# Kernel tuning notes

Hardware: AMD Instinct MI355X
Metric: run time of the kernel (lower is better)

Reference implementation:

```python
"""One inference step of a 1-layer hybrid streaming encoder (Griffin-style parallel branches).

Layer (per layer l < DEPTH):
  xn = RMSNorm(x)
  [x_rnn | x_pool | gate_logits] = xn @ w_in        (one combined input projection)
  branch A: causal depthwise conv (width 4) -> RG-LRU (block-diagonal gates, per-token scan)
  branch B: multi-scale causal trailing-mean pooling (windows 2,4,8,16 on 4 channel groups),
            minus the token, per-group linear map, per-channel scale
  merged = sigmoid(g_A) * (A @ w_br_lru) + sigmoid(g_B) * (B @ w_br_pool)
  x = x + merged @ w_out
  x = x + ConvFFN(RMSNorm(x))    (up-projection -> causal depthwise conv width 3 -> GeGLU -> down)
final RMSNorm.

Inputs:
  x_prompt (BATCH, SEQ, D_MODEL)           first SEQ frames of new streams (positions 0..SEQ-1)
  x_sample (DEC_BATCH, DEC_SEQ, D_MODEL)   next frames of running streams (positions PAST_LEN..)
  state_lru_h    (DEPTH, DEC_BATCH, D_RNN)                 RG-LRU hidden state
  state_lru_conv (DEPTH, DEC_BATCH, LRU_CONV-1, D_RNN)     last 3 RG-LRU conv input rows
  state_pool     (DEPTH, DEC_BATCH, POOL_HIST, D_POOL)     last 15 pooling input rows
  state_ffn_conv (DEPTH, DEC_BATCH, FFN_CONV-1, 2*D_FF)    last 2 up-projected FFN rows
  followed by the weights (leading DEPTH axis per layer, norm_final shared).
Output tuple:
  (y_prompt (BATCH, SEQ, D_MODEL), y_sample (DEC_BATCH, DEC_SEQ, D_MODEL),
   new_lru_h_prompt (DEPTH, BATCH, D_RNN), new_lru_conv_prompt (DEPTH, BATCH, 3, D_RNN),
   new_pool_prompt (DEPTH, BATCH, 15, D_POOL), new_ffn_conv_prompt (DEPTH, BATCH, 2, 2*D_FF),
   new_lru_h_sample (DEPTH, DEC_BATCH, D_RNN), new_lru_conv_sample (DEPTH, DEC_BATCH, 3, D_RNN),
   new_pool_sample (DEPTH, DEC_BATCH, 15, D_POOL), new_ffn_conv_sample (DEPTH, DEC_BATCH, 2, 2*D_FF))
"""
import jax, jax.numpy as jnp
from jax import lax

D_MODEL = 1024
BATCH = 8
SEQ = 4096
DEPTH = 1
DEC_BATCH = 16
DEC_SEQ = 16
PAST_LEN = 2048

D_RNN = D_MODEL
N_LRU_BLOCKS = 16
LRU_BLOCK = D_RNN // N_LRU_BLOCKS
LRU_CONV = 4
LRU_C = 8.0
D_POOL = D_MODEL
POOL_WINDOWS = (2, 4, 8, 16)
N_POOL_GROUPS = len(POOL_WINDOWS)
POOL_GROUP = D_POOL // N_POOL_GROUPS
POOL_HIST = max(POOL_WINDOWS) - 1
N_BRANCH = 2
D_IN = D_RNN + D_POOL + N_BRANCH * D_MODEL
D_FF = 3 * D_MODEL
FFN_CONV = 3
EPS = 1e-6


def rmsnorm(x, g):
    xf = x.astype(jnp.float32)
    y = xf * lax.rsqrt(jnp.mean(xf * xf, axis=-1, keepdims=True) + EPS)
    return (y * g.astype(jnp.float32)).astype(x.dtype)


def causal_dwconv(x, prev, w, b):
    width = w.shape[0]
    t_len = x.shape[1]
    buf = jnp.concatenate([prev.astype(x.dtype), x], axis=1)
    y = buf[:, 0:t_len] * w[0]
    for k in range(1, width):
        y = y + buf[:, k:k + t_len] * w[k]
    return y + b, buf[:, -(width - 1):]


def rg_lru(u, h0, w_a, b_a, w_x, b_x, lam):
    bsz, t_len, _ = u.shape
    ub = u.reshape(bsz, t_len, N_LRU_BLOCKS, LRU_BLOCK)
    r = jax.nn.sigmoid(jnp.einsum('btnc,ncd->btnd', ub, w_a).reshape(bsz, t_len, D_RNN) + b_a)
    i = jax.nn.sigmoid(jnp.einsum('btnc,ncd->btnd', ub, w_x).reshape(bsz, t_len, D_RNN) + b_x)
    log_a = (-LRU_C * r.astype(jnp.float32)) * jax.nn.softplus(-lam.astype(jnp.float32))
    a = jnp.exp(log_a)
    mult = jnp.sqrt(-jnp.expm1(2.0 * log_a))
    b = mult * (i * u).astype(jnp.float32)
    b = b.at[:, 0].add(a[:, 0] * h0.astype(jnp.float32))

    def combine(left, right):
        a1, b1 = left
        a2, b2 = right
        return a1 * a2, a2 * b1 + b2

    _, h = lax.associative_scan(combine, (a, b), axis=1)
    return h.astype(u.dtype), h[:, -1]


def multiscale_pool(p, prev, offset, w_pool, scale):
    bsz, t_len, _ = p.shape
    buf = jnp.concatenate([prev.astype(p.dtype), p], axis=1)
    buf_f = buf.astype(jnp.float32)
    cs = jnp.concatenate([jnp.zeros((bsz, 1, D_POOL), jnp.float32), jnp.cumsum(buf_f, axis=1)], axis=1)
    end = cs[:, POOL_HIST + 1:]
    pos = offset + jnp.arange(t_len)
    outs = []
    for g, w in enumerate(POOL_WINDOWS):
        sl = slice(g * POOL_GROUP, (g + 1) * POOL_GROUP)
        start = POOL_HIST + 1 - w
        s = end[..., sl] - cs[:, start:start + t_len, sl]
        cnt = jnp.minimum(pos + 1, w).astype(jnp.float32)[None, :, None]
        outs.append(s / cnt)
    pooled = (jnp.concatenate(outs, axis=-1) - p.astype(jnp.float32)).astype(p.dtype)
    pooled = pooled.reshape(bsz, t_len, N_POOL_GROUPS, POOL_GROUP)
    y = jnp.einsum('btgc,gcd->btgd', pooled, w_pool).reshape(bsz, t_len, D_POOL) * scale
    return y, buf[:, -POOL_HIST:]


def conv_ffn(xn, prev, w_up, w_conv, b_conv, w_down):
    h = xn @ w_up
    h, new_buf = causal_dwconv(h, prev, w_conv, b_conv)
    g, v = h[..., :D_FF], h[..., D_FF:]
    return (jax.nn.gelu(g) * v) @ w_down, new_buf


def trunk_layer(x, h0, lru_buf, pool_buf, ffn_buf, offset,
                norm_mix, w_in, conv_lru_w, conv_lru_b, w_ra, b_ra, w_ix, b_ix, lru_lambda,
                w_pool, pool_scale, w_br_lru, w_br_pool, w_out,
                norm_ffn, w_up, conv_ffn_w, conv_ffn_b, w_down):
    bsz, t_len, _ = x.shape
    xn = rmsnorm(x, norm_mix)
    z = xn @ w_in
    x_rnn = z[..., :D_RNN]
    x_pool = z[..., D_RNN:D_RNN + D_POOL]
    gate_logits = z[..., D_RNN + D_POOL:].reshape(bsz, t_len, N_BRANCH, D_MODEL)
    u, new_lru_buf = causal_dwconv(x_rnn, lru_buf, conv_lru_w, conv_lru_b)
    h, h_last = rg_lru(u, h0, w_ra, b_ra, w_ix, b_ix, lru_lambda)
    pp, new_pool_buf = multiscale_pool(x_pool, pool_buf, offset, w_pool, pool_scale)
    gates = jax.nn.sigmoid(gate_logits)
    merged = gates[:, :, 0] * (h @ w_br_lru) + gates[:, :, 1] * (pp @ w_br_pool)
    x = x + merged @ w_out
    f, new_ffn_buf = conv_ffn(rmsnorm(x, norm_ffn), ffn_buf, w_up, conv_ffn_w, conv_ffn_b, w_down)
    x = x + f
    return x, h_last, new_lru_buf, new_pool_buf, new_ffn_buf


def run_stack(x, st_h, st_lru, st_pool, st_ffn, offset, layer_w, norm_final):
    hs, lrus, pools, ffns = [], [], [], []
    for l in range(DEPTH):
        x, h_last, lb, pb, fb = trunk_layer(x, st_h[l], st_lru[l], st_pool[l], st_ffn[l], offset,
                                           *[w[l] for w in layer_w])
        hs.append(h_last)
        lrus.append(lb)
        pools.append(pb)
        ffns.append(fb)
    return (rmsnorm(x, norm_final), jnp.stack(hs), jnp.stack(lrus), jnp.stack(pools), jnp.stack(ffns))


def setup_inputs(seed: int = 0) -> dict:
    key = jax.random.key(seed)
    ks = jax.random.split(key, 32)

    def nrm(k, shape, scale):
        return jax.random.normal(k, shape, jnp.float32) * scale

    u_lam = jax.random.uniform(ks[12], (DEPTH, D_RNN), jnp.float32, 0.9, 0.999)
    return {
        'x_prompt': nrm(ks[0], (BATCH, SEQ, D_MODEL), 1.0),
        'x_sample': nrm(ks[1], (DEC_BATCH, DEC_SEQ, D_MODEL), 1.0),
        'state_lru_h': nrm(ks[2], (DEPTH, DEC_BATCH, D_RNN), 0.5),
        'state_lru_conv': nrm(ks[3], (DEPTH, DEC_BATCH, LRU_CONV - 1, D_RNN), 1.0),
        'state_pool': nrm(ks[4], (DEPTH, DEC_BATCH, POOL_HIST, D_POOL), 1.0),
        'state_ffn_conv': nrm(ks[5], (DEPTH, DEC_BATCH, FFN_CONV - 1, 2 * D_FF), 1.0),
        'norm_mix': 1.0 + nrm(ks[6], (DEPTH, D_MODEL), 0.02),
        'w_in': nrm(ks[7], (DEPTH, D_MODEL, D_IN), D_MODEL ** -0.5),
        'conv_lru_w': nrm(ks[8], (DEPTH, LRU_CONV, D_RNN), 0.5),
        'conv_lru_b': nrm(ks[9], (DEPTH, D_RNN), 0.02),
        'w_ra': nrm(ks[10], (DEPTH, N_LRU_BLOCKS, LRU_BLOCK, LRU_BLOCK), LRU_BLOCK ** -0.5),
        'b_ra': nrm(ks[11], (DEPTH, D_RNN), 0.02),
        'w_ix': nrm(ks[13], (DEPTH, N_LRU_BLOCKS, LRU_BLOCK, LRU_BLOCK), LRU_BLOCK ** -0.5),
        'b_ix': nrm(ks[14], (DEPTH, D_RNN), 0.02),
        'lru_lambda': jnp.log(u_lam) - jnp.log1p(-u_lam),
        'w_pool': nrm(ks[15], (DEPTH, N_POOL_GROUPS, POOL_GROUP, POOL_GROUP), POOL_GROUP ** -0.5),
        'pool_scale': 1.0 + nrm(ks[16], (DEPTH, D_POOL), 0.02),
        'w_br_lru': nrm(ks[17], (DEPTH, D_RNN, D_MODEL), D_RNN ** -0.5),
        'w_br_pool': nrm(ks[18], (DEPTH, D_POOL, D_MODEL), D_POOL ** -0.5),
        'w_out': nrm(ks[19], (DEPTH, D_MODEL, D_MODEL), D_MODEL ** -0.5),
        'norm_ffn': 1.0 + nrm(ks[20], (DEPTH, D_MODEL), 0.02),
        'w_up': nrm(ks[21], (DEPTH, D_MODEL, 2 * D_FF), D_MODEL ** -0.5),
        'conv_ffn_w': nrm(ks[22], (DEPTH, FFN_CONV, 2 * D_FF), 0.5),
        'conv_ffn_b': nrm(ks[23], (DEPTH, 2 * D_FF), 0.02),
        'w_down': nrm(ks[24], (DEPTH, D_FF, D_MODEL), D_FF ** -0.5),
        'norm_final': 1.0 + nrm(ks[25], (D_MODEL,), 0.02),
    }


def reference(x_prompt, x_sample, state_lru_h, state_lru_conv, state_pool, state_ffn_conv,
              norm_mix, w_in, conv_lru_w, conv_lru_b, w_ra, b_ra, w_ix, b_ix, lru_lambda,
              w_pool, pool_scale, w_br_lru, w_br_pool, w_out,
              norm_ffn, w_up, conv_ffn_w, conv_ffn_b, w_down, norm_final):
    layer_w = (norm_mix, w_in, conv_lru_w, conv_lru_b, w_ra, b_ra, w_ix, b_ix, lru_lambda,
               w_pool, pool_scale, w_br_lru, w_br_pool, w_out,
               norm_ffn, w_up, conv_ffn_w, conv_ffn_b, w_down)
    dt = x_prompt.dtype
    p_h0 = jnp.zeros((DEPTH, BATCH, D_RNN), jnp.float32)
    p_lru0 = jnp.zeros((DEPTH, BATCH, LRU_CONV - 1, D_RNN), dt)
    p_pool0 = jnp.zeros((DEPTH, BATCH, POOL_HIST, D_POOL), dt)
    p_ffn0 = jnp.zeros((DEPTH, BATCH, FFN_CONV - 1, 2 * D_FF), dt)
    y_prompt, p_h, p_lru, p_pool, p_ffn = run_stack(x_prompt, p_h0, p_lru0, p_pool0, p_ffn0, 0,
                                                    layer_w, norm_final)
    y_sample, s_h, s_lru, s_pool, s_ffn = run_stack(x_sample, state_lru_h, state_lru_conv, state_pool,
                                                    state_ffn_conv, PAST_LEN, layer_w, norm_final)
    return (y_prompt, y_sample, p_h, p_lru, p_pool, p_ffn, s_h, s_lru, s_pool, s_ffn)
```

## Files before the change

kernel.hip:

```cpp
#include <hip/hip_runtime.h>
#include <cstdio>
#include <cstdint>
#define MK_ONE_LAUNCH 1
namespace pg8 {
#define PG8_LAS __attribute__((address_space(3)))
typedef unsigned short bf16_t;
typedef short bf16x8 __attribute__((ext_vector_type(8)));
typedef float f32x4 __attribute__((ext_vector_type(4)));
typedef unsigned u32x4 __attribute__((ext_vector_type(4)));
typedef unsigned u32x2 __attribute__((ext_vector_type(2)));
constexpr int BM = 256, BK = 64, HALF = 128, HTB = HALF * BK * 2  , STAGE_BYTES = 8 * HTB, NXCD = 8, WGM = 8;

__host__ __device__ __forceinline__ int lds_byte(int r, int c) { const int st = (r >> 4) * 2 + (c >> 5), rr = r & 15, cc = c & 31, ob = rr * 64 + cc * 2; return st * 1024 + (ob ^ (((ob >> 9) & 1) << 5)); }
__host__ __device__ __forceinline__ void stage_rc(int b, int& R, int& C) { const int st = b / 1024, sb = b % 1024, swz = sb ^ (((sb >> 9) & 1) << 5); R = (st >> 1) * 16 + swz / 64; C = (st & 1) * 32 + (swz % 64) / 2; }
__host__ __device__ __forceinline__ int perm32(int rho) { const int n = rho >> 4, i = rho & 15; return 8 * (i >> 2) + 4 * n + (i & 3); }
__host__ __device__ __forceinline__ int amap_row(int R) { return 128 * (R >> 6) + 8 * (R & 15) + ((R >> 4) & 3); }

struct Unit { int pm, pn; };
struct Gemm { const bf16_t* A; const bf16_t* Bt; int K, lda, ldb; };

struct StaticOrder {
    int nM, nN, nwg, G, c;
    __host__ __device__ void init(int M, int N, int G_, int c_) { nM = M / BM; nN = N / BM; nwg = nM * nN; G = G_; c = c_; }
    __host__ __device__ bool next(int i, Unit& u) const {
// ... 199 lines not shown
}
}
constexpr int NWAVES = 8;
constexpr int DM = 1024, NBATCH = 8, SEQ = 4096, SBATCH = 16, SSEQ = 16, PAST = 2048;
constexpr int MP = NBATCH * SEQ, MS = SBATCH * SSEQ, M = MP + MS, NTILE = M / 256, STILE = MP / 256;
constexpr int DIN = 4096, DFF = 3072, DUP = 6144;
constexpr float EPS = 1e-6f;
constexpr size_t OFF_Y = 0, OFF_HP = (size_t)M * DM, OFF_LCP = OFF_HP + NBATCH * DM, OFF_PLP = OFF_LCP + NBATCH * 3 * DM, OFF_FCP = OFF_PLP + NBATCH * 15 * DM,
                 OFF_HS = OFF_FCP + NBATCH * 2 * DUP, OFF_LCS = OFF_HS + SBATCH * DM, OFF_PLS = OFF_LCS + SBATCH * 3 * DM, OFF_FCS = OFF_PLS + SBATCH * 15 * DM,
                 OUT_TOTAL = OFF_FCS + SBATCH * 2 * DUP;
constexpr size_t MiB = 1u << 20;
constexpr size_t WS_CTL = 0, CTL_ZERO_BYTES = 64 * 1024;
constexpr size_t WS_WIN = 1 * MiB, WS_WCAT = 9 * MiB, WS_WOUT = 13 * MiB, WS_WUP = 15 * MiB, WS_WDN = 27 * MiB, WS_WG = 33 * MiB;
constexpr size_t WS_SSQ = 33 * MiB + 512 * 1024, WS_SSQ2 = 37 * MiB + 768 * 1024, WS_SUMM = WS_SSQ;
static_assert(WS_SSQ + (size_t)M * 128 <= WS_SSQ2 && WS_SSQ2 + (size_t)M * 128 <= 42 * MiB, "ssq map");
constexpr size_t WS_R0 = 42 * MiB, WS_R1 = 107 * MiB, WS_R2 = 236 * MiB, WS_R3 = 365 * MiB, WS_WBP = 494 * MiB, WS_WPOOL = 496 * MiB, WS_END = 497 * MiB;
static_assert((size_t)M * DM * 2 <= WS_R1 - WS_R0 && (size_t)M * 2048 * 2 <= WS_R2 - WS_R1 && (size_t)M * 2048 * 2 <= WS_R3 - WS_R2 && (size_t)M * 2048 * 2 <= WS_END - WS_R3 && (size_t)M * DFF * 2 <= WS_END - WS_R2, "ws map");
constexpr int CW_BAR = 1024, CW_PANEL = 8192;
constexpr int RING_BYTES = 131072;
constexpr int MISC_OFF = RING_BYTES, RS_OFF = RING_BYTES + 512, EDGE_START_OFF = RS_OFF + 4096, EDGE_MID_OFF = EDGE_START_OFF + 2048, EDGE_PREV_OFF = EDGE_MID_OFF + 2048;
constexpr int LDS_BYTES = 147456;
static_assert(EDGE_PREV_OFF + 2048 <= LDS_BYTES, "LDS map");

#define GAS __attribute__((address_space(1)))
#define LAS __attribute__((address_space(3)))
typedef unsigned short bf16;
typedef unsigned v4u __attribute__((ext_vector_type(4)));
typedef unsigned v2u __attribute__((ext_vector_type(2)));
typedef float f32x4 __attribute__((ext_vector_type(4)));
typedef short bf16x8 __attribute__((ext_vector_type(8)));
#define LDS_WAIT() asm volatile("s_waitcnt lgkmcnt(0)" ::: "memory")
#define VM_WAIT() asm volatile("s_waitcnt vmcnt(0)" ::: "memory")
__device__ __forceinline__ unsigned f2bf(float f) { unsigned u = __builtin_bit_cast(unsigned, f); return (u + 0x7fffu + ((u >> 16) & 1u)) >> 16; }
__device__ __forceinline__ unsigned pk2(float lo, float hi) { return f2bf(lo) | (f2bf(hi) << 16); }
__device__ __forceinline__ float bflo(unsigned w) { return __builtin_bit_cast(float, w << 16); }
__device__ __forceinline__ float bfhi(unsigned w) { return __builtin_bit_cast(float, w & 0xffff0000u); }
__device__ __forceinline__ float sigmoidf_fast(float x) { return __builtin_amdgcn_rcpf(1.0f + __builtin_amdgcn_exp2f(-1.4426950408889634f * x)); }
__device__ __forceinline__ float gelu_tanh(float g) { const float z = g * (1.0f + 0.044715f * g * g); return g * __builtin_amdgcn_rcpf(1.0f + __builtin_amdgcn_exp2f(-2.302208198f * z)); }
__device__ __forceinline__ float wave_sum(float v) {
#pragma unroll
    for (int o = 1; o < 64; o <<= 1) v += __shfl_xor(v, o);
    return v;
}

#define XB_TMO      128
#define XB_XCNT(j)  (256  + 64 * (j))
#define XB_XSUB(j)  (1280 + 64 * (j))
#define XB_XGEN(j)  (2304 + 64 * (j))
#define XB_TOP      3328
#define XB_TOPGEN   3392
#define XCD_BAR_WORDS 3456
#define XB_SPIN_CAP (1u << 20)
static_assert((CW_BAR + XCD_BAR_WORDS) <= CW_PANEL && (CW_PANEL + 32 * 132) * 4 <= (int)CTL_ZERO_BYTES, "control words inside the memset region");
// ... 193 lines not shown
struct EpiW {
    static constexpr bool PERM = true, AMAP = false, MID = false;
    bf16* O;
    template <int NA, int NB> __device__ __forceinline__ void run(f32x4 (&acc)[NA][NB][4][2], const Unit& u, int rowoff, int coloff, int wr, int wc, int fr, int fq) const {
        const int row0 = u.pm * 256 + rowoff + wr * 64 + fr, col0 = u.pn * 256 + coloff + wc * 32 + 8 * fq;
#pragma unroll
        for (int ai = 0; ai < NA; ++ai)
#pragma unroll
            for (int m = 0; m < 4; ++m)
#pragma unroll
                for (int bj = 0; bj < NB; ++bj) { const f32x4 v0 = acc[ai][bj][m][0], v1 = acc[ai][bj][m][1];
                    v4u w; w.x = pg8::cvt_pk_bf16(v0[0], v0[1]); w.y = pg8::cvt_pk_bf16(v0[2], v0[3]); w.z = pg8::cvt_pk_bf16(v1[0], v1[1]); w.w = pg8::cvt_pk_bf16(v1[2], v1[3]);
                    *(v4u*)(O + (size_t)(row0 + ai * 128 + m * 16) * 2048 + col0 + bj * 128) = w; }
    }
};
struct EpiUpS {
    static constexpr bool PERM = true, AMAP = false, MID = false;
    bf16* ACT; const float* cw; const float* cb; const float* stf; float* ofs; const float* SSQ;
    template <int NA, int NB> __device__ __forceinline__ void run(f32x4 (&acc)[NA][NB][4][2], const Unit& u, int rowoff, int coloff, int wr, int wc, int fr, int fq) const {
        static_assert(NA == 1 && NB == 2, "sample FFN epilogue works on half sub-units");
        int pn_ = u.pn, ro_ = rowoff, fr_ = fr, fq_ = fq, wr_ = wr, wc_ = wc; asm volatile("" : "+s"(pn_), "+s"(ro_), "+v"(fr_), "+v"(fq_), "+s"(wr_), "+s"(wc_));
        const int cbase = 32 * wc_ + 8 * fq_, gcol = 128 * pn_ + cbase;
#pragma unroll
        for (int m = 0; m < 4; ++m) {
            asm volatile("" ::: "memory");
            const int lrow = ro_ + wr_ * 64 + m * 16 + fr_, seq = lrow >> 4; const size_t row = (size_t)MP + lrow;
            const float rs = row_rs(SSQ, row);
            unsigned pk[4];
#pragma unroll
            for (int n = 0; n < 2; ++n) { f32x4 gc;
// ... 6 lines not shown
                    if (fr_ < 2) { const f32x4 s1 = *(const f32x4*)(stf + (size_t)(seq * 2 + 1) * DUP + oc); if (fr_ == 0) { hm1 = s1; hm2 = *(const f32x4*)(stf + (size_t)(seq * 2 + 0) * DUP + oc); } else hm2 = s1; }
                    if (fr_ >= 14) *(f32x4*)(ofs + (size_t)(seq * 2 + (fr_ - 14)) * DUP + oc) = h;
                    const f32x4 c = bb + w0 * hm2 + w1 * hm1 + w2 * h;
                    if (bj == 0) gc = c;
                    else { f32x4 a;
#pragma unroll
                        for (int e = 0; e < 4; ++e) a[e] = gelu_tanh(gc[e]) * c[e];
                        pk[2 * n] = pg8::cvt_pk_bf16(a[0], a[1]); pk[2 * n + 1] = pg8::cvt_pk_bf16(a[2], a[3]); } } }
            v4u w; w.x = pk[0]; w.y = pk[1]; w.z = pk[2]; w.w = pk[3];
            *(v4u*)(ACT + row * DFF + gcol) = w;
        }
    }
};
struct EpiUp {
    static constexpr bool PERM = true, AMAP = true, MID = false;
    bf16* ACT; const float* cw; const float* cb; const float* stf; float* ofp; float* ofs; LAS unsigned char* lx; int pm0;
    template <int NA, int NB> __device__ __forceinline__ void run(f32x4 (&acc)[NA][NB][4][2], const Unit& u, int, int, int wr, int wc, int fr, int fq) const {
        int pm_ = u.pm, pn_ = u.pn, fr_ = fr, fq_ = fq; asm volatile("" : "+s"(pm_), "+s"(pn_), "+v"(fr_), "+v"(fq_));
        const bool samp = (pm_ == STILE); const int j = pm_ - pm0;
        const LAS float* RS = (const LAS float*)(lx + RS_OFF) + j * 256 + 128 * wr + 8 * fr_;
        const f32x4 rsa = *(const LAS f32x4*)RS, rsb = *(const LAS f32x4*)(RS + 4);
        const float rs[8] = {rsa[0], rsa[1], rsa[2], rsa[3], rsb[0], rsb[1], rsb[2], rsb[3]};
        const int cbase = 32 * wc + 8 * fq_, gcol = 128 * pn_ + cbase;
        const LAS float* Ein = (const LAS float*)(lx + (wr == 0 ? (j == 0 ? EDGE_START_OFF : EDGE_PREV_OFF) : EDGE_MID_OFF));
        LAS float* Eout = (LAS float*)(lx + (wr == 0 ? EDGE_MID_OFF : EDGE_PREV_OFF));
        const int seq = samp ? (8 * wr + (fr_ >> 1)) : (pm_ >> 4);
        const bool lastp = (!samp) && ((pm_ & 15) == 15) && wr == 1 && fr_ == 15;
        bf16* ap = ACT + (size_t)(pm_ * 256 + 128 * wr + 8 * fr_) * DFF + gcol;
#pragma unroll
        for (int n = 0; n < 2; ++n) {
            f32x4 gc[8];
#pragma unroll
            for (int bj = 0; bj < 2; ++bj) {
                const int cc = bj * 128 + cbase + 4 * n, oc = bj * DFF + gcol + 4 * n;
                const f32x4 w0 = *(const f32x4*)(cw + oc), w1 = *(const f32x4*)(cw + DUP + oc), w2 = *(const f32x4*)(cw + 2 * DUP + oc), bb = *(const f32x4*)(cb + oc);
                const f32x4 h6 = acc[1][bj][2][n] * rs[6], h7 = acc[1][bj][3][n] * rs[7];
                f32x4 hm1, hm2;
#pragma unroll
                for (int e = 0; e < 4; ++e) { hm1[e] = __shfl_up(h7[e], 1, 16); hm2[e] = __shfl_up(h6[e], 1, 16); }
                if (!samp) {
                    if (fr_ == 0) { hm2 = *(const LAS f32x4*)(Ein + cc); hm1 = *(const LAS f32x4*)(Ein + 256 + cc); }
                    if (fr_ == 15) { *(LAS f32x4*)(Eout + cc) = h6; *(LAS f32x4*)(Eout + 256 + cc) = h7; }
                    if (lastp) { *(f32x4*)(ofp + (size_t)(seq * 2 + 0) * DUP + oc) = h6; *(f32x4*)(ofp + (size_t)(seq * 2 + 1) * DUP + oc) = h7; }
                } else {
                    if (!(fr_ & 1)) { hm2 = *(const f32x4*)(stf + (size_t)(seq * 2 + 0) * DUP + oc); hm1 = *(const f32x4*)(stf + (size_t)(seq * 2 + 1) * DUP + oc); }
                    else { *(f32x4*)(ofs + (size_t)(seq * 2 + 0) * DUP + oc) = h6; *(f32x4*)(ofs + (size_t)(seq * 2 + 1) * DUP + oc) = h7; }
                }
                f32x4 p2 = hm2, p1 = hm1;
#pragma unroll
                for (int q = 0; q < 8; ++q) {
                    const f32x4 hq = (q == 6) ? h6 : (q == 7) ? h7 : acc[q >> 2][bj][q & 3][n] * rs[q];
                    const f32x4 c = bb + w0 * p2 + w1 * p1 + w2 * hq;
                    p2 = p1; p1 = hq;
                    if (bj == 0) gc[q] = c;
                    else { f32x4 a;
#pragma unroll
                        for (int e = 0; e < 4; ++e) a[e] = gelu_tanh(gc[q][e]) * c[e];
                        v2u w; w.x = pg8::cvt_pk_bf16(a[0], a[1]); w.y = pg8::cvt_pk_bf16(a[2], a[3]);
                        *(v2u*)(ap + (size_t)q * DFF + 4 * n) = w; }
                }
            }
        }
        LDS_WAIT();
    }
};
template <class RowMap>
__device__ __forceinline__ void p0_transpose_item(const float* W, int ldw, int k0, int n0, bf16* WT, size_t ldt, int kcol0, RowMap drow, const float* kscale, LAS float* scr, int lane) {
#pragma unroll 8
    for (int i = 0; i < 32; ++i) { const int kk = 2 * i + (lane >> 5); float v = W[(size_t)(k0 + kk) * ldw + n0 + (lane & 31)]; if (kscale) v *= kscale[k0 + kk]; scr[kk * 33 + (lane & 31)] = v; }
    LDS_WAIT(); asm volatile("" ::: "memory");
    const int c = lane & 7;
#pragma unroll
    for (int j = 0; j < 4; ++j) { const int n = (lane >> 3) + 8 * j; const LAS float* s = scr + (8 * c) * 33 + n;
        v4u o; o.x = pk2(s[0 * 33], s[1 * 33]); o.y = pk2(s[2 * 33], s[3 * 33]); o.z = pk2(s[4 * 33], s[5 * 33]); o.w = pk2(s[6 * 33], s[7 * 33]);
// ... 318 lines not shown
    }
}
__device__ __forceinline__ void state_copy(const KP& p, int gtid, int gthreads) {
    const bf16* ZR = (const bf16*)(p.ws + WS_R1);
    constexpr int N1 = NBATCH * 3 * DM, N2 = NBATCH * 15 * DM, N3 = SBATCH * 3 * DM, N4 = SBATCH * 15 * DM;
    for (int i = gtid; i < N1 + N2 + N3 + N4; i += gthreads) {
        int r = i; size_t row, col; float* dst;
        if (r < N1) { const int b = r / (3 * DM), k = (r / DM) % 3, c = r % DM; row = (size_t)b * SEQ + SEQ - 3 + k; col = c; dst = p.out + OFF_LCP + r; }
        else if ((r -= N1) < N2) { const int b = r / (15 * DM), k = (r / DM) % 15, c = r % DM; row = (size_t)b * SEQ + SEQ - 15 + k; col = 1024 + c; dst = p.out + OFF_PLP + r; }
        else if ((r -= N2) < N3) { const int b = r / (3 * DM), k = (r / DM) % 3, c = r % DM; row = (size_t)MP + b * SSEQ + SSEQ - 3 + k; col = c; dst = p.out + OFF_LCS + r; }
        else { r -= N3; const int b = r / (15 * DM), k = (r / DM) % 15, c = r % DM; row = (size_t)MP + b * SSEQ + SSEQ - 15 + k; col = 1024 + c; dst = p.out + OFF_PLS + r; }
        *dst = __builtin_bit_cast(float, (unsigned)ZR[row * 2048 + col] << 16);
    }
}

__device__ __forceinline__ void strip_pre(const KP& p, LAS unsigned char* lds, int pm0, int pn, int cnt, int tid, int lane, int wave) {
    const float* SSQ = (const float*)(p.ws + WS_SSQ); const bf16* XG2 = (const bf16*)(p.ws + WS_R1); const bf16* Wup_t = (const bf16*)(p.ws + WS_WUP);
    LAS float* RS = (LAS float*)(lds + RS_OFF); LAS float* ES = (LAS float*)(lds + EDGE_START_OFF);
    __syncthreads();
    for (int i = tid; i < cnt * 256; i += NWAVES * 64) RS[i] = row_rs(SSQ, (size_t)pm0 * 256 + i);
    if (pm0 != STILE && (pm0 & 15) != 0) {
        float xa[2][16], rsh[2];
#pragma unroll
        for (int r = 0; r < 2; ++r) { const size_t row = (size_t)pm0 * 256 - 2 + r;
            const v4u w0 = *(const v4u*)(XG2 + row * DM + 16 * lane), w1 = *(const v4u*)(XG2 + row * DM + 16 * lane + 8);
            xa[r][0] = bflo(w0.x); xa[r][1] = bfhi(w0.x); xa[r][2] = bflo(w0.y); xa[r][3] = bfhi(w0.y); xa[r][4] = bflo(w0.z); xa[r][5] = bfhi(w0.z); xa[r][6] = bflo(w0.w); xa[r][7] = bfhi(w0.w);
            xa[r][8] = bflo(w1.x); xa[r][9] = bfhi(w1.x); xa[r][10] = bflo(w1.y); xa[r][11] = bfhi(w1.y); xa[r][12] = bflo(w1.z); xa[r][13] = bfhi(w1.z); xa[r][14] = bflo(w1.w); xa[r][15] = bfhi(w1.w);
            rsh[r] = row_rs(SSQ, row); }
        for (int c = 0; c < 32; ++c) { const int tc = 32 * wave + c; const bf16* wr_ = Wup_t + (size_t)(256 * pn + tc) * DM + 16 * lane;
            const v4u w0 = *(const v4u*)wr_, w1 = *(const v4u*)(wr_ + 8);
            const float wv[16] = {bflo(w0.x), bfhi(w0.x), bflo(w0.y), bfhi(w0.y), bflo(w0.z), bfhi(w0.z), bflo(w0.w), bfhi(w0.w), bflo(w1.x), bfhi(w1.x), bflo(w1.y), bfhi(w1.y), bflo(w1.z), bfhi(w1.z), bflo(w1.w), bfhi(w1.w)};
            float p0 = 0.f, p1 = 0.f;
#pragma unroll
            for (int e = 0; e < 16; ++e) { p0 += xa[0][e] * wv[e]; p1 += xa[1][e] * wv[e]; }
            p0 = wave_sum(p0); p1 = wave_sum(p1);
            if (lane == 0) { ES[tc] = p0 * rsh[0]; ES[256 + tc] = p1 * rsh[1]; } }
    } else { ES[tid] = 0.f; }
    __syncthreads();
}

__device__ __forceinline__ void final_norm(const KP& p, int gw, int NGW, int lane) {
    const float* SSQ2 = (const float*)(p.ws + WS_SSQ2); const float* gf = p.in[I_NFIN];
    f32x4 gv[4];
#pragma unroll
    for (int j = 0; j < 4; ++j) gv[j] = *((const f32x4*)gf + lane + 64 * j);
    for (int m = gw; m < M; m += NGW) {
        const float sv = (lane < 32) ? SSQ2[(size_t)m * 32 + lane] : 0.f;
        const float rstd = 1.0f / sqrtf(wave_sum(sv) * (1.f / DM) + EPS);
        f32x4* yr = (f32x4*)(p.out + OFF_Y + (size_t)m * DM) + lane;
#pragma unroll
        for (int j = 0; j < 4; ++j) { const f32x4 v = yr[64 * j]; yr[64 * j] = v * rstd * gv[j]; }
    }
}
#ifndef MK_ONE_LAUNCH
#define MK_ONE_LAUNCH 1
#endif
#ifndef PG8_SP2
#define PG8_SP2 true
#endif
#ifndef PG8_ALIGN
#define PG8_ALIGN true
#endif
#ifndef FUSE_FINAL
#define FUSE_FINAL 1
#endif
constexpr int N_PHASES = 10;
__global__ void __launch_bounds__(NWAVES * 64, 2) mk_fwd(KP p) {
    extern __shared__ __attribute__((aligned(16))) unsigned char lds_raw[];
    LAS unsigned char* lds = (LAS unsigned char*)lds_raw;
    const int tid = threadIdx.x, lane = tid & 63, wave = __builtin_amdgcn_readfirstlane(tid >> 6);
    const int G = gridDim.x, bx = blockIdx.x, vcu = (G % 8 == 0) ? (bx % 8) * (G / 8) + bx / 8 : bx;
    volatile LAS unsigned* MISC = (volatile LAS unsigned*)(lds + MISC_OFF);
    if (tid < 32) MISC[tid] = 0u;
    __syncthreads();
    unsigned* ctl = (unsigned*)(p.ws + WS_CTL);
    const int lo = p.ph_lo, hi = p.ph_hi;
    XcdBarrier bar; bar.bar = ctl + CW_BAR; bar.x = 0; bar.st = MISC + 8;
    if (hi - lo > 1) bar = xcd_barrier_post(ctl + CW_BAR, MISC + 8);
#ifndef PH_MASK
#define PH_MASK 0x3ff
#endif
#define IN(k) (((PH_MASK >> (k)) & 1) && lo <= (k) && (k) < hi)
#ifndef REP_MASK
#define REP_MASK 0
#endif
#define PH(k) if (IN(k)) for (int rep_ = 0; rep_ <= ((REP_MASK >> (k)) & 1); ++rep_)
#define REPBAR() do { if (rep_) xcd_barrier(bar); } while (0)
#define SEAM(k) do { if (IN(k) && IN((k) + 1)) xcd_barrier(bar); } while (0)
    unsigned char* ws = p.ws;
    bf16* XN = (bf16*)(ws + WS_R0); bf16* MG = (bf16*)(ws + WS_R0); bf16* ZR = (bf16*)(ws + WS_R1); bf16* XG2 = (bf16*)(ws + WS_R1);
    bf16* GT = (bf16*)(ws + WS_R2); bf16* HP = (bf16*)(ws + WS_R3); bf16* ACT = (bf16*)(ws + WS_R2);
    bf16* Win_t = (bf16*)(ws + WS_WIN); bf16* Wcat_t = (bf16*)(ws + WS_WCAT); bf16* Wout_t = (bf16*)(ws + WS_WOUT); bf16* Wup_t = (bf16*)(ws + WS_WUP); bf16* Wdn_t = (bf16*)(ws + WS_WDN);
    float* SSQ = (float*)(ws + WS_SSQ); float* SSQ2 = (float*)(ws + WS_SSQ2);
    float* Y = p.out + OFF_Y;

// ... 29 lines not shown
    PH(6) { REPBAR();
        pg8::Gemm g{MG, Wout_t, DM, DM, DM}; pg8::StaticOrder S; S.init(MP, DM, G, bx);
        EpiRes<false> E{p.in[I_XP], p.in[I_XS], Y, XG2, SSQ};
        pg8::gemm_phase<EpiRes<false>, pg8::StaticOrder, PG8_ALIGN, PG8_SP2>(lds, g, S, E);
        for (int su = bx; su < 16; su += G) pg8::sub_gemm<1>(lds, g, STILE, su >> 2, (su >> 1) & 1, su & 1, E);
    }
    SEAM(6);
    PH(7) { REPBAR();
        pg8::Gemm g{XG2, Wup_t, DM, DM, DM};
        { EpiUpS ES{ACT, p.in[I_CFW], p.in[I_CFB], p.in[I_STFFN], p.out + OFF_FCS, SSQ};
          for (int su = bx; su < 48; su += G) pg8::sub_gemm<2>(lds, g, STILE, su >> 1, su & 1, 0, ES); }
        for (int sidx = vcu; sidx < 768; sidx += G) {
            const int rg = sidx >> 8, v = sidx & 255, x = v >> 5, w = v & 31, pm0 = 4 * (4 * x + (w >> 3)), pn = 8 * rg + (w & 7);
            strip_pre(p, lds, pm0, pn, 4, tid, lane, wave);
            pg8::StripOrder S{pm0, pn, 4};
            EpiUp E{ACT, p.in[I_CFW], p.in[I_CFB], p.in[I_STFFN], p.out + OFF_FCP, p.out + OFF_FCS, lds, pm0};
            pg8::gemm_phase<EpiUp, pg8::StripOrder, false, PG8_SP2>(lds, g, S, E);
        }
    }
    SEAM(7);
    const bool fuse_final = (G == 256) && FUSE_FINAL;
    PH(8) { REPBAR();
        pg8::Gemm g{ACT, Wdn_t, DFF, DFF, DFF}; pg8::StaticOrder S; S.init(MP, DM, G, bx);
        if (fuse_final) {
            EpiFinal E{Y, XG2, p.in[I_NFIN], SSQ2, ctl + CW_PANEL, ctl + CW_BAR + XB_TMO, lds};
            pg8::gemm_phase<EpiFinal, pg8::StaticOrder, true  , PG8_SP2>(lds, g, S, E);
            for (int su = bx; su < 16; su += G) pg8::sub_gemm<1>(lds, g, STILE, su >> 2, (su >> 1) & 1, su & 1, E);
        } else {
            EpiRes<true> E{nullptr, nullptr, Y, XG2, SSQ2};
            pg8::gemm_phase<EpiRes<true>, pg8::StaticOrder, PG8_ALIGN, PG8_SP2>(lds, g, S, E);
            for (int su = bx; su < 16; su += G) pg8::sub_gemm<1>(lds, g, STILE, su >> 2, (su >> 1) & 1, su & 1, E);
        }
    }
    if (!fuse_final) { SEAM(8);
        PH(9) { REPBAR(); final_norm(p, vcu * NWAVES + wave, G * NWAVES, lane); } }
#undef IN
#undef SEAM
}

extern "C" void kernel_launch(void* const* d_in, const int* in_sizes, int n_in, void* d_out, int out_size, void* d_ws, size_t ws_size, hipStream_t stream) {
    static int grid = 0;
    if (grid == 0) {
        if (n_in != 26 || in_sizes[0] != MP * DM || (size_t)out_size != OUT_TOTAL || ws_size < WS_END) {
            fprintf(stderr, "kernel_launch: unexpected shapes: n_in %d in0 %d out %d ws %zu (need %zu)\n", n_in, n_in > 0 ? in_sizes[0] : -1, out_size, ws_size, (size_t)WS_END); grid = -1; return; }
        int dev = 0, cus = 0, per_cu = 0;
        if (hipGetDevice(&dev) != hipSuccess || hipDeviceGetAttribute(&cus, hipDeviceAttributeMultiprocessorCount, dev) != hipSuccess) { fprintf(stderr, "kernel_launch: device query failed\n"); grid = -1; return; }
        if (hipFuncSetAttribute((const void*)mk_fwd, hipFuncAttributeMaxDynamicSharedMemorySize, LDS_BYTES) != hipSuccess) { fprintf(stderr, "kernel_launch: hipFuncSetAttribute failed\n"); grid = -1; return; }
        if (hipOccupancyMaxActiveBlocksPerMultiprocessor(&per_cu, (const void*)mk_fwd, NWAVES * 64, LDS_BYTES) != hipSuccess || per_cu < 1) {
            fprintf(stderr, "kernel_launch: occupancy query reports %d blocks per CU\n", per_cu); (void)hipGetLastError(); per_cu = 1; }
        grid = cus;
        fprintf(stderr, "kernel_launch: grid %d (cus %d, occupancy %d/CU)\n", grid, cus, per_cu);
    }
    if (grid < 0) return;
    if (hipMemsetAsync((char*)d_ws + WS_CTL, 0, CTL_ZERO_BYTES, stream) != hipSuccess) { fprintf(stderr, "kernel_launch: memset failed\n"); return; }
    KP a{};
    for (int i = 0; i < 26; ++i) a.in[i] = (const float*)d_in[i];
    a.out = (float*)d_out; a.ws = (unsigned char*)d_ws;
#if MK_ONE_LAUNCH
    a.ph_lo = 0; a.ph_hi = N_PHASES;
    hipLaunchKernelGGL(mk_fwd, dim3(grid), dim3(NWAVES * 64), LDS_BYTES, stream, a);
#else
#ifndef PROBE_PHASE
#define PROBE_PHASE -1
#endif
    { const int phs[7] = {0, 1, 2, 4, 6, 7, 8};
      for (int i = 0; i < 7; ++i) { const int k = phs[i]; a.ph_lo = k; a.ph_hi = k + 1;
          for (int rep = 0; rep < (k == PROBE_PHASE ? 2 : 1); ++rep) hipLaunchKernelGGL(mk_fwd, dim3(grid), dim3(NWAVES * 64), LDS_BYTES, stream, a); } }
#endif
    const hipError_t le = hipPeekAtLastError();
    if (le != hipSuccess) fprintf(stderr, "kernel_launch: launch failed: %s\n", hipGetErrorName(le));
}
```

Before: 1.456 ms.

## Drop strip halo recompute in FFN up-projection; fix strip boundaries in a later phase

```diff
diff --git a/kernel.hip b/kernel.hip
--- a/kernel.hip
+++ b/kernel.hip
@@ -237,13 +237,14 @@
 constexpr size_t WS_WIN = 1 * MiB, WS_WCAT = 9 * MiB, WS_WOUT = 13 * MiB, WS_WUP = 15 * MiB, WS_WDN = 27 * MiB, WS_WG = 33 * MiB;
 constexpr size_t WS_SSQ = 33 * MiB + 512 * 1024, WS_SSQ2 = 37 * MiB + 768 * 1024, WS_SUMM = WS_SSQ;
 static_assert(WS_SSQ + (size_t)M * 128 <= WS_SSQ2 && WS_SSQ2 + (size_t)M * 128 <= 42 * MiB, "ssq map");
-constexpr size_t WS_R0 = 42 * MiB, WS_R1 = 107 * MiB, WS_R2 = 236 * MiB, WS_R3 = 365 * MiB, WS_WBP = 494 * MiB, WS_WPOOL = 496 * MiB, WS_END = 497 * MiB;
+constexpr size_t WS_R0 = 42 * MiB, WS_R1 = 107 * MiB, WS_R2 = 236 * MiB, WS_R3 = 365 * MiB, WS_WBP = 494 * MiB, WS_WPOOL = 496 * MiB, WS_HA = 497 * MiB, WS_HB = 499 * MiB, WS_END = 501 * MiB;
 static_assert((size_t)M * DM * 2 <= WS_R1 - WS_R0 && (size_t)M * 2048 * 2 <= WS_R2 - WS_R1 && (size_t)M * 2048 * 2 <= WS_R3 - WS_R2 && (size_t)M * 2048 * 2 <= WS_END - WS_R3 && (size_t)M * DFF * 2 <= WS_END - WS_R2, "ws map");
 constexpr int CW_BAR = 1024, CW_PANEL = 8192;
 constexpr int RING_BYTES = 131072;
 constexpr int MISC_OFF = RING_BYTES, RS_OFF = RING_BYTES + 512, EDGE_START_OFF = RS_OFF + 4096, EDGE_MID_OFF = EDGE_START_OFF + 2048, EDGE_PREV_OFF = EDGE_MID_OFF + 2048;
-constexpr int LDS_BYTES = 147456;
-static_assert(EDGE_PREV_OFF + 2048 <= LDS_BYTES, "LDS map");
+constexpr int CWL_OFF = EDGE_PREV_OFF + 4096;
+constexpr int LDS_BYTES = 155648;
+static_assert(CWL_OFF + 4096 <= LDS_BYTES, "LDS map");
 
 #define GAS __attribute__((address_space(1)))
 #define LAS __attribute__((address_space(3)))
@@ -260,6 +261,7 @@
 __device__ __forceinline__ float bfhi(unsigned w) { return __builtin_bit_cast(float, w & 0xffff0000u); }
 __device__ __forceinline__ float sigmoidf_fast(float x) { return __builtin_amdgcn_rcpf(1.0f + __builtin_amdgcn_exp2f(-1.4426950408889634f * x)); }
 __device__ __forceinline__ float gelu_tanh(float g) { const float z = g * (1.0f + 0.044715f * g * g); return g * __builtin_amdgcn_rcpf(1.0f + __builtin_amdgcn_exp2f(-2.302208198f * z)); }
+__device__ __forceinline__ float dpp_shr1(float v) { return __builtin_bit_cast(float, __builtin_amdgcn_update_dpp(__builtin_bit_cast(int, v), __builtin_bit_cast(int, v), 0x111  , 0xf, 0xf, false)); }
 __device__ __forceinline__ float wave_sum(float v) {
 #pragma unroll
     for (int o = 1; o < 64; o <<= 1) v += __shfl_xor(v, o);
@@ -483,6 +485,32 @@
                     *(v4u*)(O + (size_t)(row0 + ai * 128 + m * 16) * 2048 + col0 + bj * 128) = w; }
     }
 };
+template <bool AM> struct EpiNull {
+    static constexpr bool PERM = true, AMAP = AM, MID = false;
+    template <int NA, int NB> __device__ __forceinline__ void run(f32x4 (&acc)[NA][NB][4][2], const Unit&, int, int, int, int, int, int) const {
+#pragma unroll
+        for (int ai = 0; ai < NA; ++ai)
+#pragma unroll
+            for (int bj = 0; bj < NB; ++bj)
+#pragma unroll
+                for (int m = 0; m < 4; ++m) { asm volatile("" :: "v"(acc[ai][bj][m][0]), "v"(acc[ai][bj][m][1])); }
+    }
+};
+struct EpiZScratch {
+    static constexpr bool PERM = true, AMAP = false, MID = false;
+    bf16* scr;
+    template <int NA, int NB> __device__ __forceinline__ void run(f32x4 (&acc)[NA][NB][4][2], const Unit& u, int rowoff, int coloff, int wr, int wc, int fr, int fq) const {
+        const int row0 = wr * 64 + fr, col0 = wc * 32 + 8 * fq;
+#pragma unroll
+        for (int ai = 0; ai < NA; ++ai)
+#pragma unroll
+            for (int m = 0; m < 4; ++m) { bf16* rowp = scr + (size_t)(row0 + ai * 128 + m * 16) * 256 + col0;
+#pragma unroll
+                for (int bj = 0; bj < NB; ++bj) { f32x4 v0 = acc[ai][bj][m][0], v1 = acc[ai][bj][m][1];
+                    v4u w; w.x = pg8::cvt_pk_bf16(v0[0], v0[1]); w.y = pg8::cvt_pk_bf16(v0[2], v0[3]); w.z = pg8::cvt_pk_bf16(v1[0], v1[1]); w.w = pg8::cvt_pk_bf16(v1[2], v1[3]);
+                    *(v4u*)(rowp + bj * 128) = w; } }
+    }
+};
 struct EpiUpS {
     static constexpr bool PERM = true, AMAP = false, MID = false;
     bf16* ACT; const float* cw; const float* cb; const float* stf; float* ofs; const float* SSQ;
@@ -519,7 +547,7 @@
 };
 struct EpiUp {
     static constexpr bool PERM = true, AMAP = true, MID = false;
-    bf16* ACT; const float* cw; const float* cb; const float* stf; float* ofp; float* ofs; LAS unsigned char* lx; int pm0;
+    bf16* ACT; const float* cw; const float* cb; const float* stf; float* ofp; float* ofs; LAS unsigned char* lx; int pm0; bf16* scr; float* HA; float* HB;
     template <int NA, int NB> __device__ __forceinline__ void run(f32x4 (&acc)[NA][NB][4][2], const Unit& u, int, int, int wr, int wc, int fr, int fq) const {
         int pm_ = u.pm, pn_ = u.pn, fr_ = fr, fq_ = fq; asm volatile("" : "+s"(pm_), "+s"(pn_), "+v"(fr_), "+v"(fq_));
         const bool samp = (pm_ == STILE); const int j = pm_ - pm0;
@@ -527,26 +555,36 @@
         const f32x4 rsa = *(const LAS f32x4*)RS, rsb = *(const LAS f32x4*)(RS + 4);
         const float rs[8] = {rsa[0], rsa[1], rsa[2], rsa[3], rsb[0], rsb[1], rsb[2], rsb[3]};
         const int cbase = 32 * wc + 8 * fq_, gcol = 128 * pn_ + cbase;
-        const LAS float* Ein = (const LAS float*)(lx + (wr == 0 ? (j == 0 ? EDGE_START_OFF : EDGE_PREV_OFF) : EDGE_MID_OFF));
-        LAS float* Eout = (LAS float*)(lx + (wr == 0 ? EDGE_MID_OFF : EDGE_PREV_OFF));
+        const LAS float* Ein = (const LAS float*)(lx + (wr == 0 ? (j == 0 ? EDGE_START_OFF : EDGE_PREV_OFF + 2048 * (j & 1)) : EDGE_MID_OFF));
+        LAS float* Eout = (LAS float*)(lx + (wr == 0 ? EDGE_MID_OFF : EDGE_PREV_OFF + 2048 * ((j + 1) & 1)));
         const int seq = samp ? (8 * wr + (fr_ >> 1)) : (pm_ >> 4);
-        const bool lastp = (!samp) && ((pm_ & 15) == 15) && wr == 1 && fr_ == 15;
-        bf16* ap = ACT + (size_t)(pm_ * 256 + 128 * wr + 8 * fr_) * DFF + gcol;
+        const bool lastp = (!samp) && !scr && ((pm_ & 15) == 15) && wr == 1 && fr_ == 15;
+        if (!samp && fr_ == 15) {
+#pragma unroll
+            for (int n = 0; n < 2; ++n)
+#pragma unroll
+                for (int bj = 0; bj < 2; ++bj) { const int cc = bj * 128 + cbase + 4 * n;
+                    *(LAS f32x4*)(Eout + cc) = acc[1][bj][2][n] * rs[6]; *(LAS f32x4*)(Eout + 256 + cc) = acc[1][bj][3][n] * rs[7]; } }
+        asm volatile("s_waitcnt lgkmcnt(0)" ::: "memory"); __builtin_amdgcn_s_barrier(); asm volatile("" ::: "memory");
+        const size_t astr = scr ? 128 : DFF;
+        bf16* ap = scr ? scr + (size_t)(128 * wr + 8 * fr_) * 128 + cbase : ACT + (size_t)(pm_ * 256 + 128 * wr + 8 * fr_) * DFF + gcol;
 #pragma unroll
         for (int n = 0; n < 2; ++n) {
             f32x4 gc[8];
 #pragma unroll
             for (int bj = 0; bj < 2; ++bj) {
                 const int cc = bj * 128 + cbase + 4 * n, oc = bj * DFF + gcol + 4 * n;
-                const f32x4 w0 = *(const f32x4*)(cw + oc), w1 = *(const f32x4*)(cw + DUP + oc), w2 = *(const f32x4*)(cw + 2 * DUP + oc), bb = *(const f32x4*)(cb + oc);
+                const LAS float* cwl = (const LAS float*)(lx + CWL_OFF) + cc;
+                const f32x4 w0 = *(const LAS f32x4*)cwl, w1 = *(const LAS f32x4*)(cwl + 256), w2 = *(const LAS f32x4*)(cwl + 512), bb = *(const LAS f32x4*)(cwl + 768);
                 const f32x4 h6 = acc[1][bj][2][n] * rs[6], h7 = acc[1][bj][3][n] * rs[7];
                 f32x4 hm1, hm2;
 #pragma unroll
-                for (int e = 0; e < 4; ++e) { hm1[e] = __shfl_up(h7[e], 1, 16); hm2[e] = __shfl_up(h6[e], 1, 16); }
+                for (int e = 0; e < 4; ++e) { hm1[e] = dpp_shr1(h7[e]); hm2[e] = dpp_shr1(h6[e]); }
                 if (!samp) {
                     if (fr_ == 0) { hm2 = *(const LAS f32x4*)(Ein + cc); hm1 = *(const LAS f32x4*)(Ein + 256 + cc); }
-                    if (fr_ == 15) { *(LAS f32x4*)(Eout + cc) = h6; *(LAS f32x4*)(Eout + 256 + cc) = h7; }
                     if (lastp) { *(f32x4*)(ofp + (size_t)(seq * 2 + 0) * DUP + oc) = h6; *(f32x4*)(ofp + (size_t)(seq * 2 + 1) * DUP + oc) = h7; }
+                    if (j == 3 && wr == 1 && fr_ == 15 && !scr) { float* ha = HA + ((size_t)((pm0 >> 2) + 1) * 24 + pn_) * 512 + cc; *(f32x4*)ha = h6; *(f32x4*)(ha + 256) = h7; }
+                    if (j == 0 && wr == 0 && fr_ == 0 && !scr) { float* hb = HB + ((size_t)(pm0 >> 2) * 24 + pn_) * 512 + cc; *(f32x4*)hb = acc[0][bj][0][n] * rs[0]; *(f32x4*)(hb + 256) = acc[0][bj][1][n] * rs[1]; }
                 } else {
                     if (!(fr_ & 1)) { hm2 = *(const f32x4*)(stf + (size_t)(seq * 2 + 0) * DUP + oc); hm1 = *(const f32x4*)(stf + (size_t)(seq * 2 + 1) * DUP + oc); }
                     else { *(f32x4*)(ofs + (size_t)(seq * 2 + 0) * DUP + oc) = h6; *(f32x4*)(ofs + (size_t)(seq * 2 + 1) * DUP + oc) = h7; }
@@ -562,7 +600,7 @@
 #pragma unroll
                         for (int e = 0; e < 4; ++e) a[e] = gelu_tanh(gc[q][e]) * c[e];
                         v2u w; w.x = pg8::cvt_pk_bf16(a[0], a[1]); w.y = pg8::cvt_pk_bf16(a[2], a[3]);
-                        *(v2u*)(ap + (size_t)q * DFF + 4 * n) = w; }
+                        *(v2u*)(ap + (size_t)q * astr + 4 * n) = w; }
                 }
             }
         }
@@ -911,29 +949,34 @@
     }
 }
 
-__device__ __forceinline__ void strip_pre(const KP& p, LAS unsigned char* lds, int pm0, int pn, int cnt, int tid, int lane, int wave) {
+template <int MODE = 0> __device__ __forceinline__ void strip_pre(const KP& p, LAS unsigned char* lds, int pm0, int pn, int cnt, int tid, int lane, int wave) {
     const float* SSQ = (const float*)(p.ws + WS_SSQ); const bf16* XG2 = (const bf16*)(p.ws + WS_R1); const bf16* Wup_t = (const bf16*)(p.ws + WS_WUP);
-    LAS float* RS = (LAS float*)(lds + RS_OFF); LAS float* ES = (LAS float*)(lds + EDGE_START_OFF);
+    LAS float* RS = (LAS float*)(lds + RS_OFF); LAS float* ES = (LAS float*)(lds + EDGE_START_OFF); LAS float* CWL = (LAS float*)(lds + CWL_OFF);
     __syncthreads();
-    for (int i = tid; i < cnt * 256; i += NWAVES * 64) RS[i] = row_rs(SSQ, (size_t)pm0 * 256 + i);
-    if (pm0 != STILE && (pm0 & 15) != 0) {
-        float xa[2][16], rsh[2];
-#pragma unroll
-        for (int r = 0; r < 2; ++r) { const size_t row = (size_t)pm0 * 256 - 2 + r;
-            const v4u w0 = *(const v4u*)(XG2 + row * DM + 16 * lane), w1 = *(const v4u*)(XG2 + row * DM + 16 * lane + 8);
-            xa[r][0] = bflo(w0.x); xa[r][1] = bfhi(w0.x); xa[r][2] = bflo(w0.y); xa[r][3] = bfhi(w0.y); xa[r][4] = bflo(w0.z); xa[r][5] = bfhi(w0.z); xa[r][6] = bflo(w0.w); xa[r][7] = bfhi(w0.w);
-            xa[r][8] = bflo(w1.x); xa[r][9] = bfhi(w1.x); xa[r][10] = bflo(w1.y); xa[r][11] = bfhi(w1.y); xa[r][12] = bflo(w1.z); xa[r][13] = bfhi(w1.z); xa[r][14] = bflo(w1.w); xa[r][15] = bfhi(w1.w);
-            rsh[r] = row_rs(SSQ, row); }
-        for (int c = 0; c < 32; ++c) { const int tc = 32 * wave + c; const bf16* wr_ = Wup_t + (size_t)(256 * pn + tc) * DM + 16 * lane;
-            const v4u w0 = *(const v4u*)wr_, w1 = *(const v4u*)(wr_ + 8);
-            const float wv[16] = {bflo(w0.x), bfhi(w0.x), bflo(w0.y), bfhi(w0.y), bflo(w0.z), bfhi(w0.z), bflo(w0.w), bfhi(w0.w), bflo(w1.x), bfhi(w1.x), bflo(w1.y), bfhi(w1.y), bflo(w1.z), bfhi(w1.z), bflo(w1.w), bfhi(w1.w)};
-            float p0 = 0.f, p1 = 0.f;
-#pragma unroll
-            for (int e = 0; e < 16; ++e) { p0 += xa[0][e] * wv[e]; p1 += xa[1][e] * wv[e]; }
-            p0 = wave_sum(p0); p1 = wave_sum(p1);
-            if (lane == 0) { ES[tc] = p0 * rsh[0]; ES[256 + tc] = p1 * rsh[1]; } }
-    } else { ES[tid] = 0.f; }
+#pragma unroll
+    for (int k = 0; k < 2; ++k) { const int idx = tid + k * (NWAVES * 64), vec = idx >> 8, col = idx & 255, oc = (col >> 7) * DFF + 128 * pn + (col & 127);
+        CWL[idx] = vec < 3 ? p.in[I_CFW][(size_t)vec * DUP + oc] : p.in[I_CFB][oc]; }
+    if (MODE != 2) for (int i = tid; i < cnt * 256; i += NWAVES * 64) RS[i] = row_rs(SSQ, (size_t)pm0 * 256 + i);
+    ES[tid] = 0.f;
     __syncthreads();
+}
+
+__device__ __forceinline__ void strip_fix(const KP& p, int gtid, int gthreads) {
+    const float* HA = (const float*)(p.ws + WS_HA); const float* HB = (const float*)(p.ws + WS_HB); bf16* ACT = (bf16*)(p.ws + WS_R2);
+    const float* cw = p.in[I_CFW]; const float* cb = p.in[I_CFB];
+    for (int i = gtid; i < 32 * 24 * 128; i += gthreads) {
+        const int c = i & 127, sp = i >> 7, pn = sp % 24, sr = sp / 24;
+        if ((sr & 3) == 0) continue;
+        const float* ha = HA + (size_t)sp * 512; const float* hb = HB + (size_t)sp * 512;
+        float hg[4], hv[4];
+        hg[0] = ha[c]; hg[1] = ha[256 + c]; hg[2] = hb[c]; hg[3] = hb[256 + c];
+        hv[0] = ha[128 + c]; hv[1] = ha[384 + c]; hv[2] = hb[128 + c]; hv[3] = hb[384 + c];
+        const int og = 128 * pn + c, ov = DFF + og;
+        const float g0 = cw[og], g1 = cw[DUP + og], g2 = cw[2 * DUP + og], gb = cb[og], v0 = cw[ov], v1 = cw[DUP + ov], v2 = cw[2 * DUP + ov], vb = cb[ov];
+#pragma unroll
+        for (int t = 0; t < 2; ++t) { const float cg = gb + g0 * hg[t] + g1 * hg[t + 1] + g2 * hg[t + 2], cv = vb + v0 * hv[t] + v1 * hv[t + 1] + v2 * hv[t + 2];
+            ACT[((size_t)sr * 1024 + t) * DFF + og] = (bf16)f2bf(gelu_tanh(cg) * cv); }
+    }
 }
 
 __device__ __forceinline__ void final_norm(const KP& p, int gw, int NGW, int lane) {
@@ -961,7 +1004,7 @@
 #ifndef FUSE_FINAL
 #define FUSE_FINAL 1
 #endif
-constexpr int N_PHASES = 10;
+constexpr int N_PHASES = 11;
 __global__ void __launch_bounds__(NWAVES * 64, 2) mk_fwd(KP p) {
     extern __shared__ __attribute__((aligned(16))) unsigned char lds_raw[];
     LAS unsigned char* lds = (LAS unsigned char*)lds_raw;
@@ -975,7 +1018,7 @@
     XcdBarrier bar; bar.bar = ctl + CW_BAR; bar.x = 0; bar.st = MISC + 8;
     if (hi - lo > 1) bar = xcd_barrier_post(ctl + CW_BAR, MISC + 8);
 #ifndef PH_MASK
-#define PH_MASK 0x3ff
+#define PH_MASK 0xfff
 #endif
 #define IN(k) (((PH_MASK >> (k)) & 1) && lo <= (k) && (k) < hi)
 #ifndef REP_MASK
@@ -1035,13 +1078,15 @@
             const int rg = sidx >> 8, v = sidx & 255, x = v >> 5, w = v & 31, pm0 = 4 * (4 * x + (w >> 3)), pn = 8 * rg + (w & 7);
             strip_pre(p, lds, pm0, pn, 4, tid, lane, wave);
             pg8::StripOrder S{pm0, pn, 4};
-            EpiUp E{ACT, p.in[I_CFW], p.in[I_CFB], p.in[I_STFFN], p.out + OFF_FCP, p.out + OFF_FCS, lds, pm0};
-            pg8::gemm_phase<EpiUp, pg8::StripOrder, false, PG8_SP2>(lds, g, S, E);
+            EpiUp E{ACT, p.in[I_CFW], p.in[I_CFB], p.in[I_STFFN], p.out + OFF_FCP, p.out + OFF_FCS, lds, pm0, nullptr, (float*)(ws + WS_HA), (float*)(ws + WS_HB)};
+            pg8::gemm_phase<EpiUp, pg8::StripOrder, true, PG8_SP2>(lds, g, S, E);
         }
     }
     SEAM(7);
+    PH(8) { REPBAR(); strip_fix(p, bx * NWAVES * 64 + tid, G * NWAVES * 64); }
+    SEAM(8);
     const bool fuse_final = (G == 256) && FUSE_FINAL;
-    PH(8) { REPBAR();
+    PH(9) { REPBAR();
         pg8::Gemm g{ACT, Wdn_t, DFF, DFF, DFF}; pg8::StaticOrder S; S.init(MP, DM, G, bx);
         if (fuse_final) {
             EpiFinal E{Y, XG2, p.in[I_NFIN], SSQ2, ctl + CW_PANEL, ctl + CW_BAR + XB_TMO, lds};
@@ -1053,8 +1098,60 @@
             for (int su = bx; su < 16; su += G) pg8::sub_gemm<1>(lds, g, STILE, su >> 2, (su >> 1) & 1, su & 1, E);
         }
     }
-    if (!fuse_final) { SEAM(8);
-        PH(9) { REPBAR(); final_norm(p, vcu * NWAVES + wave, G * NWAVES, lane); } }
+#ifndef EXP
+#define EXP 0
+#endif
+#if EXP != 0
+    if (lo == 11) {
+#if EXP == 1
+        pg8::Gemm g{XG2, Wup_t, DM, DM, DM};
+        for (int sidx = vcu; sidx < 768; sidx += G) {
+            const int rg = sidx >> 8, v = sidx & 255, x = v >> 5, w = v & 31, pm0 = 4 * (4 * x + (w >> 3)), pn = 8 * rg + (w & 7);
+            pg8::StripOrder S{pm0, pn, 4}; EpiNull<true> E;
+            pg8::gemm_phase<EpiNull<true>, pg8::StripOrder, true, PG8_SP2>(lds, g, S, E);
+        }
+#elif EXP == 2
+        pg8::Gemm g{XN, Win_t, DM, DM, DM}; pg8::StaticOrder S; S.init(MP, DIN, G, bx); EpiNull<false> E;
+        pg8::gemm_phase<EpiNull<false>, pg8::StaticOrder, PG8_ALIGN, PG8_SP2>(lds, g, S, E);
+#elif EXP == 3
+        pg8::Gemm g{XG2, Wup_t, DM, DM, DM}; pg8::StaticOrder S; S.init(MP, DUP, G, bx); EpiNull<true> E;
+        pg8::gemm_phase<EpiNull<true>, pg8::StaticOrder, true, PG8_SP2>(lds, g, S, E);
+#elif EXP == 5
+        pg8::Gemm g{XN, Win_t, DM, DM, DM}; pg8::StaticOrder S; S.init(MP, DIN, G, bx); EpiZScratch E{HP + (size_t)bx * 65536};
+        pg8::gemm_phase<EpiZScratch, pg8::StaticOrder, PG8_ALIGN, PG8_SP2>(lds, g, S, E);
+#elif EXP == 6
+        pg8::Gemm g{XG2, Wup_t, DM, DM, DM};
+        for (int sidx = vcu; sidx < 768; sidx += G) {
+            const int rg = sidx >> 8, v = sidx & 255, x = v >> 5, w = v & 31, pm0 = 4 * (4 * x + (w >> 3)), pn = 8 * rg + (w & 7);
+            strip_pre(p, lds, pm0, pn, 4, tid, lane, wave);
+            pg8::StripOrder S{pm0, pn, 4};
+            EpiUp E{ACT, p.in[I_CFW], p.in[I_CFB], p.in[I_STFFN], p.out + OFF_FCP, p.out + OFF_FCS, lds, pm0, HP + (size_t)bx * 256 * 128, nullptr, nullptr};
+            pg8::gemm_phase<EpiUp, pg8::StripOrder, true, PG8_SP2>(lds, g, S, E);
+        }
+#elif EXP == 7
+        pg8::Gemm g{XG2, Wup_t, DM, DM, DM};
+        for (int sidx = vcu; sidx < 768; sidx += G) {
+            const int rg = sidx >> 8, v = sidx & 255, x = v >> 5, w = v & 31, pm0 = 4 * (4 * x + (w >> 3)), pn = 8 * rg + (w & 7);
+            strip_pre(p, lds, pm0, pn, 4, tid, lane, wave);
+            pg8::StripOrder S{pm0, pn, 4}; EpiNull<true> E;
+            pg8::gemm_phase<EpiNull<true>, pg8::StripOrder, true, PG8_SP2>(lds, g, S, E);
+        }
+#elif EXP == 8 || EXP == 9
+        pg8::Gemm g{XG2, Wup_t, DM, DM, DM};
+        for (int sidx = vcu; sidx < 768; sidx += G) {
+            const int rg = sidx >> 8, v = sidx & 255, x = v >> 5, w = v & 31, pm0 = 4 * (4 * x + (w >> 3)), pn = 8 * rg + (w & 7);
+            strip_pre<EXP - 7>(p, lds, pm0, pn, 4, tid, lane, wave);
+            pg8::StripOrder S{pm0, pn, 4}; EpiNull<true> E;
+            pg8::gemm_phase<EpiNull<true>, pg8::StripOrder, true, PG8_SP2>(lds, g, S, E);
+        }
+#elif EXP == 4
+        pg8::Gemm g{ACT, Wdn_t, DFF, DFF, DFF}; pg8::StaticOrder S; S.init(MP, DM, G, bx); EpiNull<false> E;
+        pg8::gemm_phase<EpiNull<false>, pg8::StaticOrder, true, PG8_SP2>(lds, g, S, E);
+#endif
+    }
+#endif
+    if (!fuse_final) { SEAM(9);
+        PH(10) { REPBAR(); final_norm(p, vcu * NWAVES + wave, G * NWAVES, lane); } }
 #undef IN
 #undef SEAM
 }
@@ -1084,8 +1181,8 @@
 #ifndef PROBE_PHASE
 #define PROBE_PHASE -1
 #endif
-    { const int phs[7] = {0, 1, 2, 4, 6, 7, 8};
-      for (int i = 0; i < 7; ++i) { const int k = phs[i]; a.ph_lo = k; a.ph_hi = k + 1;
+    { const int phs[10] = {0, 1, 2, 4, 6, 7, 8, 9, 10, 11};
+      for (int i = 0; i < 10; ++i) { if (phs[i] == 10 && FUSE_FINAL) continue; if (phs[i] == 11 && EXP == 0) continue; const int k = phs[i]; a.ph_lo = k; a.ph_hi = k + 1;
           for (int rep = 0; rep < (k == PROBE_PHASE ? 2 : 1); ++rep) hipLaunchKernelGGL(mk_fwd, dim3(grid), dim3(NWAVES * 64), LDS_BYTES, stream, a); } }
 #endif
     const hipError_t le = hipPeekAtLastError();
```

Measured after the change: 1.418 ms. 2.6% less time.
